# Optimization experiments

Hardware: AMD Instinct MI355X
Metric: run time of the kernel (lower is better)

The kernel has to match this reference:

```python
import jax
import jax.numpy as jnp
from jax import lax
import numpy as np


D_MODEL = 2048
BATCH = 8
SEQ = 2048
DEPTH = 2

MEM_LEN = 256
D_FF = 5632
EPS = 1e-6
N_BRANCH = 3

SGU_GROUPS = 4
SGU_GROUP_DIM = D_MODEL // 8
SGU_WIDTH = SGU_GROUPS * SGU_GROUP_DIM
SGU_CHUNK = 128

FOX_HEADS = 8
FOX_HEAD_DIM = D_MODEL // 16
FOX_WIDTH = FOX_HEADS * FOX_HEAD_DIM
FOX_BLOCK = 128

GLA_HEADS = 4
GLA_DK = D_MODEL // 16
GLA_DV = D_MODEL // 8
GLA_KW = GLA_HEADS * GLA_DK
GLA_VW = GLA_HEADS * GLA_DV
GLA_GATE_RANK = 16
GLA_GATE_TAU = 16.0
GLA_CHUNK = 64

XA_HEADS = 4
XA_HEAD_DIM = D_MODEL // 16
XA_WIDTH = XA_HEADS * XA_HEAD_DIM

N_IN = (2 * SGU_WIDTH + 3 * FOX_WIDTH + FOX_HEADS + 2 * GLA_KW + GLA_VW
        + GLA_GATE_RANK + GLA_VW + N_BRANCH * D_MODEL)


def _in_widths():
    return (SGU_WIDTH, SGU_WIDTH,
            FOX_WIDTH, FOX_WIDTH, FOX_WIDTH, FOX_HEADS,
            GLA_KW, GLA_KW, GLA_VW, GLA_GATE_RANK,
            GLA_VW,
            N_BRANCH * D_MODEL)


def _split_cols(z, widths):
    idx = [int(i) for i in np.cumsum(widths)[:-1]]
    return jnp.split(z, idx, axis=-1)


def rms_norm(x, g):
    xf = x.astype(jnp.float32)
    y = xf * lax.rsqrt(jnp.mean(xf * xf, axis=-1, keepdims=True) + EPS)
    return (y * g.astype(jnp.float32)).astype(x.dtype)


def layer_norm(x, g, b):
    xf = x.astype(jnp.float32)
    mu = jnp.mean(xf, axis=-1, keepdims=True)
    xc = xf - mu
    var = jnp.mean(xc * xc, axis=-1, keepdims=True)
    y = xc * lax.rsqrt(var + EPS) * g.astype(jnp.float32) + b.astype(jnp.float32)
    return y.astype(x.dtype)


def swiglu_ffn(x, w_in, w_out):
    gate, up = jnp.split(x @ w_in, 2, axis=-1)
    return (jax.nn.silu(gate) * up) @ w_out


def sgu_branch(u, v, ln_g, ln_b, w_s, b_s):
    B, S, _ = u.shape
    n_chunks = S // SGU_CHUNK
    u = jax.nn.gelu(u)
    v = jax.nn.gelu(v)
    v = layer_norm(v.reshape(B, S, SGU_GROUPS, SGU_GROUP_DIM), ln_g, ln_b)
    v = v.reshape(B, n_chunks, SGU_CHUNK, SGU_GROUPS, SGU_GROUP_DIM)
    causal = jnp.tril(jnp.ones((SGU_CHUNK, SGU_CHUNK), dtype=bool))
    w = jnp.where(causal[None], w_s, jnp.zeros_like(w_s))
    mixed = jnp.einsum('gts,bnsgc->bntgc', w, v) + jnp.swapaxes(b_s, 0, 1)[:, :, None]
    return u * mixed.reshape(B, S, SGU_WIDTH)


def fox_branch(q, k, v, f_logit, b_f):
    B, S, _ = q.shape
    H, Dh = FOX_HEADS, FOX_HEAD_DIM
    q = q.reshape(B, S, H, Dh).transpose(0, 2, 1, 3) * (Dh ** -0.5)
    k = k.reshape(B, S, H, Dh).transpose(0, 2, 1, 3)
    v = v.reshape(B, S, H, Dh).transpose(0, 2, 1, 3)
    log_f = jax.nn.log_sigmoid((f_logit + b_f).astype(jnp.float32))
    cum = jnp.cumsum(log_f, axis=1).transpose(0, 2, 1)
    outs = []
    for i in range(S // FOX_BLOCK):
        lo = i * FOX_BLOCK
        hi = lo + FOX_BLOCK
        logits = jnp.einsum('bhtd,bhsd->bhts', q[:, :, lo:hi], k[:, :, :hi]).astype(jnp.float32)
        logits = logits + cum[:, :, lo:hi, None] - cum[:, :, None, :hi]
        causal = (lo + jnp.arange(FOX_BLOCK))[:, None] >= jnp.arange(hi)[None, :]
        logits = jnp.where(causal, logits, -jnp.inf)
        p = jax.nn.softmax(logits, axis=-1).astype(v.dtype)
        outs.append(jnp.einsum('bhts,bhsd->bhtd', p, v[:, :, :hi]))
    o = jnp.concatenate(outs, axis=2)
    return o.transpose(0, 2, 1, 3).reshape(B, S, FOX_WIDTH)


def gla_branch(q, k, v, a_low, r, w_gate, b_gate, o_norm):
    B, S, _ = q.shape
    H, dk, dv, C = GLA_HEADS, GLA_DK, GLA_DV, GLA_CHUNK
    n = S // C
    dt = v.dtype
    f32 = jnp.float32
    g = jax.nn.log_sigmoid((a_low @ w_gate + b_gate).astype(f32)) / GLA_GATE_TAU

    def chunks(t, d):
        return t.astype(f32).reshape(B, n, C, H, d).transpose(0, 1, 3, 2, 4)

    qc = chunks(q, dk) * (dk ** -0.5)
    kc = chunks(k, dk)
    vc = chunks(v, dv)
    bc = jnp.cumsum(chunks(g, dk), axis=3)
    b_last = bc[:, :, :, -1:, :]
    b_ref = bc[:, :, :, C // 2:C // 2 + 1, :]
    causal = jnp.tril(jnp.ones((C, C), dtype=bool))
    att = jnp.einsum('bnhtd,bnhsd->bnhts', qc * jnp.exp(bc - b_ref), kc * jnp.exp(b_ref - bc))
    att = jnp.where(causal, att, 0.0)
    o_intra = jnp.einsum('bnhts,bnhsv->bnhtv', att, vc)
    upd = jnp.einsum('bnhsd,bnhsv->bnhdv', kc * jnp.exp(b_last - bc), vc)
    decay = jnp.swapaxes(jnp.exp(b_last), -1, -2)

    def step(state, inp):
        dec, u_n = inp
        return dec * state + u_n, state

    init = jnp.zeros((B, H, dk, dv), f32)
    _, s_prev = lax.scan(step, init, (jnp.moveaxis(decay, 1, 0), jnp.moveaxis(upd, 1, 0)))
    s_prev = jnp.moveaxis(s_prev, 0, 1)
    o_inter = jnp.einsum('bnhtd,bnhdv->bnhtv', qc * jnp.exp(bc), s_prev)
    o = (o_intra + o_inter).transpose(0, 1, 3, 2, 4).reshape(B, S, H, dv)
    o = rms_norm(o, o_norm).reshape(B, S, GLA_VW).astype(dt)
    return o * jax.nn.silu(r)


def cross_attention(n, m, w_q, w_kv, w_o):
    B, S, _ = n.shape
    M = m.shape[1]
    q = (n @ w_q).reshape(B, S, XA_HEADS, XA_HEAD_DIM) * (XA_HEAD_DIM ** -0.5)
    k, v = jnp.split(m @ w_kv, 2, axis=-1)
    k = k.reshape(B, M, XA_HEADS, XA_HEAD_DIM)
    v = v.reshape(B, M, XA_HEADS, XA_HEAD_DIM)
    logits = jnp.einsum('bthd,bmhd->bhtm', q, k).astype(jnp.float32)
    p = jax.nn.softmax(logits, axis=-1).astype(v.dtype)
    o = jnp.einsum('bhtm,bmhd->bthd', p, v).reshape(B, S, XA_WIDTH)
    return o @ w_o


def setup_inputs(seed: int = 0) -> dict:
    key = jax.random.key(seed)
    ks = iter(jax.random.split(key, 48))
    L, D = DEPTH, D_MODEL

    def nrm(shape, scale):
        return scale * jax.random.normal(next(ks), shape, jnp.float32)

    def gain(shape):
        return 1.0 + 0.02 * jax.random.normal(next(ks), shape, jnp.float32)

    return {
        'x': nrm((BATCH, SEQ, D), 1.0),
        'mem': nrm((BATCH, MEM_LEN, D), 1.0),
        'ffn1_norm': gain((L, D)),
        'ffn1_w_in': nrm((L, D, 2 * D_FF), D ** -0.5),
        'ffn1_w_out': nrm((L, D_FF, D), D_FF ** -0.5),
        'mix_norm': gain((L, D)),
        'w_in': nrm((L, D, N_IN), D ** -0.5),
        'sgu_ln_g': gain((L, SGU_GROUPS, SGU_GROUP_DIM)),
        'sgu_ln_b': nrm((L, SGU_GROUPS, SGU_GROUP_DIM), 0.02),
        'sgu_w_s': nrm((L, SGU_GROUPS, SGU_CHUNK, SGU_CHUNK), SGU_CHUNK ** -0.5),
        'sgu_b_s': gain((L, SGU_GROUPS, SGU_CHUNK)),
        'fox_b_f': 2.0 + nrm((L, FOX_HEADS), 0.5),
        'gla_w_gate': nrm((L, GLA_GATE_RANK, GLA_KW), GLA_GATE_RANK ** -0.5),
        'gla_b_gate': nrm((L, GLA_KW), 0.01),
        'gla_o_norm': gain((L, GLA_HEADS, GLA_DV)),
        'w_branch_a': nrm((L, SGU_WIDTH, D), SGU_WIDTH ** -0.5),
        'w_branch_b': nrm((L, FOX_WIDTH, D), FOX_WIDTH ** -0.5),
        'w_branch_c': nrm((L, GLA_VW, D), GLA_VW ** -0.5),
        'w_out': nrm((L, D, D), D ** -0.5),
        'xa_norm': gain((L, D)),
        'mem_norm': gain((L, D)),
        'xa_w_q': nrm((L, D, XA_WIDTH), D ** -0.5),
        'xa_w_kv': nrm((L, D, 2 * XA_WIDTH), D ** -0.5),
        'xa_w_o': nrm((L, XA_WIDTH, D), XA_WIDTH ** -0.5),
        'ffn2_norm': gain((L, D)),
        'ffn2_w_in': nrm((L, D, 2 * D_FF), D ** -0.5),
        'ffn2_w_out': nrm((L, D_FF, D), D_FF ** -0.5),
        'final_norm': gain((D,)),
    }


def reference(x, mem, ffn1_norm, ffn1_w_in, ffn1_w_out, mix_norm, w_in,
              sgu_ln_g, sgu_ln_b, sgu_w_s, sgu_b_s, fox_b_f,
              gla_w_gate, gla_b_gate, gla_o_norm,
              w_branch_a, w_branch_b, w_branch_c, w_out,
              xa_norm, mem_norm, xa_w_q, xa_w_kv, xa_w_o,
              ffn2_norm, ffn2_w_in, ffn2_w_out, final_norm):
    h = x
    for l in range(DEPTH):
        h = h + 0.5 * swiglu_ffn(rms_norm(h, ffn1_norm[l]), ffn1_w_in[l], ffn1_w_out[l])

        n = rms_norm(h, mix_norm[l])
        (su, sv, fq, fk, fv, ff, gq, gk, gv, ga, gr, gates) = _split_cols(n @ w_in[l], _in_widths())
        y_a = sgu_branch(su, sv, sgu_ln_g[l], sgu_ln_b[l], sgu_w_s[l], sgu_b_s[l]) @ w_branch_a[l]
        y_b = fox_branch(fq, fk, fv, ff, fox_b_f[l]) @ w_branch_b[l]
        y_c = gla_branch(gq, gk, gv, ga, gr, gla_w_gate[l], gla_b_gate[l], gla_o_norm[l]) @ w_branch_c[l]
        g_a, g_b, g_c = jnp.split(jax.nn.sigmoid(gates), N_BRANCH, axis=-1)
        h = h + (g_a * y_a + g_b * y_b + g_c * y_c) @ w_out[l]

        h = h + cross_attention(rms_norm(h, xa_norm[l]), rms_norm(mem, mem_norm[l]),
                                xa_w_q[l], xa_w_kv[l], xa_w_o[l])

        h = h + 0.5 * swiglu_ffn(rms_norm(h, ffn2_norm[l]), ffn2_w_in[l], ffn2_w_out[l])
    return rms_norm(h, final_norm)
```

## Files before the change

### kernel.hip

```cpp
#include <hip/hip_runtime.h>
#include <hip/hip_cooperative_groups.h>
#include <cstdio>
#include <cstdint>
namespace cg = cooperative_groups;

#ifndef MK_LAUNCHES
#define MK_LAUNCHES 1
#endif

#define LAS __attribute__((address_space(3)))
typedef unsigned short bf16_t;
typedef short bf16x8 __attribute__((ext_vector_type(8)));
typedef float f32x4 __attribute__((ext_vector_type(4)));
typedef unsigned u32x4 __attribute__((ext_vector_type(4)));
typedef unsigned u32x2 __attribute__((ext_vector_type(2)));

constexpr int T = 16384, D = 2048, DFF = 5632, SEQ = 2048, NB = 8, MEMT = 2048  ;
constexpr int NINP = 14592;
constexpr float EPS = 1e-6f;
constexpr float LOG2E = 1.4426950408889634f, LN2 = 0.6931471805599453f;
constexpr int NTHREADS = 512;
constexpr int LDS_BYTES = 133120;
constexpr int MISC_OFF = 131072;

// ... 3 lines not shown
                 W_OUT = W_BC + SZ_BR, W_XQ = W_OUT + SZ_WOUT, W_XKV = W_XQ + SZ_XQ, W_XO = W_XKV + SZ_XKV, W_FFN2_IN = W_XO + SZ_XO, W_FFN2_OUT = W_FFN2_IN + SZ_FFN_IN,
                 W_END = W_FFN2_OUT + SZ_FFN_OUT;
constexpr size_t WS_CTL = W_END;
constexpr size_t CTL_BAR = 4096;
constexpr size_t CTL_SSQ = 4096 + 16384;
constexpr size_t CTL_BYTES = CTL_SSQ + (size_t)9 * T * 8;
constexpr size_t WS_SSQM = WS_CTL + CTL_BYTES;
constexpr size_t WS_HB = WS_SSQM + 16384;
constexpr size_t WS_MB = WS_HB + (size_t)T * D * 2;
constexpr size_t WS_MEMB = WS_MB + (size_t)T * D * 2;
constexpr size_t WS_KV = WS_MEMB + (size_t)MEMT * D * 2;
constexpr size_t WS_LOGF = WS_KV + (size_t)MEMT * 1024 * 2;
constexpr size_t WS_GA = WS_LOGF + (size_t)T * 8 * 4;
constexpr size_t WS_Z = WS_GA + (size_t)T * 16 * 4;
constexpr size_t Z_U = WS_Z, Z_FQ = Z_U + (size_t)T * 1024 * 2, Z_GR = Z_FQ + (size_t)T * 1024 * 2, Z_GATES = Z_GR + (size_t)T * 1024 * 2,
                 Z_V = Z_GATES + (size_t)T * 6144 * 2, Z_FK = Z_V + (size_t)T * 1024 * 2, Z_FV = Z_FK + (size_t)T * 1024 * 2, Z_GQ = Z_FV + (size_t)T * 1024 * 2,
                 Z_GK = Z_GQ + (size_t)T * 512 * 2, Z_GV = Z_GK + (size_t)T * 512 * 2, Z_END = Z_GV + (size_t)T * 1024 * 2;
constexpr size_t WS_MA = Z_GQ;
constexpr size_t WS_ACT = WS_Z;
constexpr size_t WS_XQB = WS_Z, WS_XOB = WS_Z + (size_t)T * 512 * 2;
constexpr size_t WS_OI = WS_MB;
constexpr size_t WS_UC = Z_END;
constexpr size_t WS_M32 = WS_UC;
constexpr size_t WS_QDF = WS_UC + (size_t)1024 * 32768 * 4;
constexpr size_t WS_DEC = WS_QDF + (size_t)1024 * 8192 * 2;
constexpr size_t WS_END = WS_DEC + (size_t)1024 * 128 * 4;
static_assert(WS_MA + (size_t)T * D * 2 <= Z_END && WS_ACT + (size_t)T * DFF * 2 <= Z_END, "aliases fit");
static_assert(WS_CTL % 256 == 0 && WS_HB % 256 == 0 && WS_Z % 256 == 0, "alignment");

typedef float f32x2_t __attribute__((ext_vector_type(2)));
typedef __bf16 bf16x2_t __attribute__((ext_vector_type(2)));
__device__ __forceinline__ unsigned cvt_pk_bf16(float lo, float hi) { const f32x2_t v = {lo, hi}; const bf16x2_t b = __builtin_convertvector(v, bf16x2_t); return __builtin_bit_cast(unsigned, b); }
__device__ __forceinline__ float bflo(unsigned u) { return __builtin_bit_cast(float, u << 16); }
__device__ __forceinline__ float bfhi(unsigned u) { return __builtin_bit_cast(float, u & 0xffff0000u); }
__device__ __forceinline__ float bf2f(bf16_t b) { return __builtin_bit_cast(float, ((unsigned)b) << 16); }
__device__ __forceinline__ bf16_t f2bf(float f) { return (bf16_t)(cvt_pk_bf16(f, 0.f) & 0xffffu); }
__device__ __forceinline__ float fexp2(float x) { return __builtin_amdgcn_exp2f(x); }
__device__ __forceinline__ float flog2(float x) { return __builtin_amdgcn_logf(x); }
__device__ __forceinline__ float frcp(float x) { return __builtin_amdgcn_rcpf(x); }
__device__ __forceinline__ float frsq(float x) { return __builtin_amdgcn_rsqf(x); }
__device__ __forceinline__ float sigmoidf_(float x) { return frcp(1.f + fexp2(-x * LOG2E)); }
__device__ __forceinline__ float siluf_(float x) { return x * sigmoidf_(x); }
__device__ __forceinline__ float gelu_tanh(float x) { const float u = x + 0.044715f * x * x * x; return x * frcp(1.f + fexp2(-2.3022082f * u)); }
__device__ __forceinline__ float logsigmoidf_(float x) { return fminf(x, 0.f) - LN2 * flog2(1.f + fexp2(-fabsf(x) * LOG2E)); }
typedef float f32x2 __attribute__((ext_vector_type(2)));
__device__ __forceinline__ f32x2 exp2_2(f32x2 t) { f32x2 e; e.x = fexp2(t.x); e.y = fexp2(t.y); return e; }
__device__ __forceinline__ f32x2 rcp_2(f32x2 d) { f32x2 r; r.x = frcp(d.x); r.y = frcp(d.y); return r; }
__device__ __forceinline__ f32x2 swiglu2(f32x2 g, f32x2 u, float na, float rs2) { const f32x2 r = rcp_2(exp2_2(g * na) + 1.0f); return (g * u) * (r * rs2); }
__device__ __forceinline__ f32x2 sigmoid2(f32x2 x, float na) { return rcp_2(exp2_2(x * na) + 1.0f); }
__device__ __forceinline__ f32x2 gelu2(f32x2 x, float rs) { const f32x2 v = x * rs; const f32x2 w = v * (v * v * 0.044715f + 1.0f); return v * rcp_2(exp2_2(w * -2.3022082f) + 1.0f); }
typedef unsigned long long u64;
__device__ __forceinline__ float rstd_of(u64 ssq) { return frsq((float)ssq * (1.0f / (2048.0f * 16777216.0f)) + EPS); }
__device__ __forceinline__ u64 ssq_fix(float s) { return (u64)__float2ull_rn(s * 16777216.0f); }

namespace pg8 {
constexpr int BM = 256, BK = 64, HALF = 128, HTB = HALF * BK * 2, STAGE_BYTES = 8 * HTB, NXCD = 8, WGM = 8;
__host__ __device__ __forceinline__ int lds_byte(int r, int c) { const int st = (r >> 4) * 2 + (c >> 5), rr = r & 15, cc = c & 31, ob = rr * 64 + cc * 2; return st * 1024 + (ob ^ (((ob >> 9) & 1) << 5)); }
__host__ __device__ __forceinline__ void stage_rc(int b, int& R, int& C) { const int st = b / 1024, sb = b % 1024, swz = sb ^ (((sb >> 9) & 1) << 5); R = (st >> 1) * 16 + swz / 64; C = (st & 1) * 32 + (swz % 64) / 2; }
__host__ __device__ __forceinline__ int perm32(int rho) { const int n = rho >> 4, i = rho & 15; return 8 * (i >> 2) + 4 * n + (i & 3); }

struct Unit { int pm, pn; };
struct Gemm { const bf16_t* A; const bf16_t* Bt; int M, N, K; };

struct StaticOrder {
    int nM, nN, nwg, G, c;
    __device__ void init(int M, int N, int G_, int c_) { nM = M / BM; nN = N / BM; nwg = nM * nN; G = G_; c = c_; }
    __device__ bool next(int i, Unit& u) const {
        const long L = (long)i * G + c; if (L >= nwg) return false;
        int wgid = (int)L; { const int q = nwg / NXCD, r = nwg % NXCD, xcd = wgid % NXCD, off = wgid / NXCD; wgid = (xcd < r ? xcd * (q + 1) : r * (q + 1) + (xcd - r) * q) + off; }
        const int nig = WGM * nN, gid = wgid / nig, fm = gid * WGM, gsz = (nM - fm) < WGM ? (nM - fm) : WGM;
        u.pm = fm + ((wgid % nig) % gsz); u.pn = (wgid % nig) / gsz; return true;
    }
};
// ... 101 lines not shown
        if constexpr (ALIGN_EPI) { if (wr == 1) PG8_BAR; }
    }
    PG8_WAIT_V(0);
    if constexpr (!ALIGN_EPI) { if (wr == 0) PG8_BAR; }
    PG8_BAR;
#undef PG8_SA
#undef PG8_SB
#undef PG8_STAGE
#undef PG8_LDA
#undef PG8_LDB
#undef PG8_MMA
#undef PG8_WAIT_V
#undef PG8_WAIT_L
#undef PG8_BAR
#undef PG8_SCHED
}

typedef f32x4 Acc[2][2][4][2];

struct EpiSwiGLU {
    bf16_t* O; const u64* ssq;
    __device__ __forceinline__ void operator()(const Acc& acc, const Unit& u, int wr, int wc, int fr, int fq) const {
        const int row0 = u.pm * BM + wr * 64 + fr, col0 = u.pn * 128 + wc * 32 + 8 * fq;
        float rsv[2][4];
#pragma unroll
        for (int ai = 0; ai < 2; ++ai)
#pragma unroll
            for (int m = 0; m < 4; ++m) rsv[ai][m] = rstd_of(ssq[row0 + ai * HALF + m * 16]);
#pragma unroll
        for (int ai = 0; ai < 2; ++ai)
#pragma unroll
            for (int m = 0; m < 4; ++m) {
                asm volatile("" ::: "memory");
                const int r = row0 + ai * HALF + m * 16; const float rs = rsv[ai][m]; const float na = -rs * LOG2E, rs2 = rs * rs;
                const f32x4 g0 = acc[ai][0][m][0], g1 = acc[ai][0][m][1], u0 = acc[ai][1][m][0], u1 = acc[ai][1][m][1];
                const f32x2 oa = swiglu2((f32x2){g0[0], g0[1]}, (f32x2){u0[0], u0[1]}, na, rs2), ob = swiglu2((f32x2){g0[2], g0[3]}, (f32x2){u0[2], u0[3]}, na, rs2);
                const f32x2 oc = swiglu2((f32x2){g1[0], g1[1]}, (f32x2){u1[0], u1[1]}, na, rs2), od = swiglu2((f32x2){g1[2], g1[3]}, (f32x2){u1[2], u1[3]}, na, rs2);
                u32x4 w; w.x = cvt_pk_bf16(oa.x, oa.y); w.y = cvt_pk_bf16(ob.x, ob.y); w.z = cvt_pk_bf16(oc.x, oc.y); w.w = cvt_pk_bf16(od.x, od.y);
                *(u32x4*)(O + (size_t)r * DFF + col0) = w;
            }
    }
};

struct EpiResid {
    const float* Hsrc; float* Hdst; bf16_t* HB; u64* ssq_out; int dry;
    __device__ __forceinline__ void operator()(const Acc& acc, const Unit& u, int wr, int wc, int fr, int fq) const {
        const int row0 = u.pm * BM + wr * 64 + fr, col0 = u.pn * BM + wc * 32 + 8 * fq;
#pragma unroll
        for (int ai = 0; ai < 2; ++ai)
#pragma unroll
            for (int m = 0; m < 4; ++m) {
                if ((m & 1) == 0) asm volatile("" ::: "memory");
                const int r = row0 + ai * HALF + m * 16; float part = 0.f;
#pragma unroll
                for (int bj = 0; bj < 2; ++bj) {
                    const size_t off = (size_t)r * D + col0 + bj * HALF;
                    const f32x4 h0 = *(const f32x4*)(Hsrc + off), h1 = *(const f32x4*)(Hsrc + off + 4);
                    const f32x4 v0 = h0 + acc[ai][bj][m][0], v1 = h1 + acc[ai][bj][m][1];
                    if (!dry) { *(f32x4*)(Hdst + off) = v0; *(f32x4*)(Hdst + off + 4) = v1; }
                    u32x4 w; w.x = cvt_pk_bf16(v0[0], v0[1]); w.y = cvt_pk_bf16(v0[2], v0[3]); w.z = cvt_pk_bf16(v1[0], v1[1]); w.w = cvt_pk_bf16(v1[2], v1[3]);
                    if (!dry) *(u32x4*)(HB + off) = w;
                    part += v0[0] * v0[0] + v0[1] * v0[1] + v0[2] * v0[2] + v0[3] * v0[3] + v1[0] * v1[0] + v1[1] * v1[1] + v1[2] * v1[2] + v1[3] * v1[3];
                }
                part += __shfl_xor(part, 16); part += __shfl_xor(part, 32);
                if (fq == 0 && !dry) atomicAdd(ssq_out + r, ssq_fix(part));
            }
    }
};

struct EpiRowScale {
    bf16_t* O; int ldc; const u64* ssq;
    __device__ __forceinline__ void operator()(const Acc& acc, const Unit& u, int wr, int wc, int fr, int fq) const {
        const int row0 = u.pm * BM + wr * 64 + fr, col0 = u.pn * BM + wc * 32 + 8 * fq;
        float rsv[2][4];
#pragma unroll
        for (int ai = 0; ai < 2; ++ai)
#pragma unroll
            for (int m = 0; m < 4; ++m) rsv[ai][m] = rstd_of(ssq[row0 + ai * HALF + m * 16]);
#pragma unroll
        for (int ai = 0; ai < 2; ++ai)
#pragma unroll
            for (int m = 0; m < 4; ++m) {
                asm volatile("" ::: "memory");
                const int r = row0 + ai * HALF + m * 16; const float rs = rsv[ai][m];
#pragma unroll
                for (int bj = 0; bj < 2; ++bj) {
                    const f32x4 v0 = acc[ai][bj][m][0] * rs, v1 = acc[ai][bj][m][1] * rs;
                    u32x4 w; w.x = cvt_pk_bf16(v0[0], v0[1]); w.y = cvt_pk_bf16(v0[2], v0[3]); w.z = cvt_pk_bf16(v1[0], v1[1]); w.w = cvt_pk_bf16(v1[2], v1[3]);
                    *(u32x4*)(O + (size_t)r * ldc + col0 + bj * HALF) = w;
                }
            }
    }
};

struct EpiWin {
    unsigned char* ws; const u64* ssq;
    __device__ __forceinline__ void operator()(const Acc& acc, const Unit& u, int wr, int wc, int fr, int fq) const {
        const int pn = u.pn; const int row0 = u.pm * BM + wr * 64 + fr;
        bf16_t* base; int ldc, colt, act = 0;
        if (pn < 4) { base = (bf16_t*)(ws + Z_U); ldc = 1024; colt = pn * 256; act = 1; }
        else if (pn < 8) { base = (bf16_t*)(ws + Z_V); ldc = 1024; colt = (pn - 4) * 256; act = 1; }
        else if (pn < 12) { base = (bf16_t*)(ws + Z_FQ); ldc = 1024; colt = (pn - 8) * 256; }
        else if (pn < 16) { base = (bf16_t*)(ws + Z_FK); ldc = 1024; colt = (pn - 12) * 256; }
        else if (pn < 20) { base = (bf16_t*)(ws + Z_FV); ldc = 1024; colt = (pn - 16) * 256; }
        else if (pn < 22) { base = (bf16_t*)(ws + Z_GQ); ldc = 512; colt = (pn - 20) * 256; }
        else if (pn < 24) { base = (bf16_t*)(ws + Z_GK); ldc = 512; colt = (pn - 22) * 256; }
        else if (pn < 28) { base = (bf16_t*)(ws + Z_GV); ldc = 1024; colt = (pn - 24) * 256; }
        else if (pn < 32) { base = (bf16_t*)(ws + Z_GR); ldc = 1024; colt = (pn - 28) * 256; }
        else { base = (bf16_t*)(ws + Z_GATES); ldc = 6144; colt = (pn - 32) * 256; act = 2; }
        const int col0 = colt + wc * 32 + 8 * fq;
        float rsv[2][4];
#pragma unroll
        for (int ai = 0; ai < 2; ++ai)
#pragma unroll
            for (int m = 0; m < 4; ++m) rsv[ai][m] = rstd_of(ssq[row0 + ai * HALF + m * 16]);
#pragma unroll
        for (int ai = 0; ai < 2; ++ai)
#pragma unroll
            for (int m = 0; m < 4; ++m) {
                asm volatile("" ::: "memory");
                const int r = row0 + ai * HALF + m * 16; const float rs = rsv[ai][m];
#pragma unroll
                for (int bj = 0; bj < 2; ++bj) {
                    const f32x4 x0 = acc[ai][bj][m][0], x1 = acc[ai][bj][m][1];
                    f32x2 a, b, c, d;
                    if (act == 1) { a = gelu2((f32x2){x0[0], x0[1]}, rs); b = gelu2((f32x2){x0[2], x0[3]}, rs); c = gelu2((f32x2){x1[0], x1[1]}, rs); d = gelu2((f32x2){x1[2], x1[3]}, rs); }
                    else if (act == 2) { const float na = -rs * LOG2E; a = sigmoid2((f32x2){x0[0], x0[1]}, na); b = sigmoid2((f32x2){x0[2], x0[3]}, na); c = sigmoid2((f32x2){x1[0], x1[1]}, na); d = sigmoid2((f32x2){x1[2], x1[3]}, na); }
                    else { a = (f32x2){x0[0], x0[1]} * rs; b = (f32x2){x0[2], x0[3]} * rs; c = (f32x2){x1[0], x1[1]} * rs; d = (f32x2){x1[2], x1[3]} * rs; }
                    u32x4 w; w.x = cvt_pk_bf16(a.x, a.y); w.y = cvt_pk_bf16(b.x, b.y); w.z = cvt_pk_bf16(c.x, c.y); w.w = cvt_pk_bf16(d.x, d.y);
                    *(u32x4*)(base + (size_t)r * ldc + col0 + bj * HALF) = w;
                }
            }
    }
};

struct EpiBranch {
    const bf16_t* gates; float* M32; bf16_t* MB; bf16_t* MA; int br;
    __device__ __forceinline__ void operator()(const Acc& acc, const Unit& u, int wr, int wc, int fr, int fq) const {
        const int row0 = u.pm * BM + wr * 64 + fr, col0 = u.pn * BM + wc * 32 + 8 * fq;
#pragma unroll
        for (int ai = 0; ai < 2; ++ai)
#pragma unroll
            for (int m = 0; m < 4; ++m) {
                if ((m & 1) == 0) asm volatile("" ::: "memory");
                const int r = row0 + ai * HALF + m * 16;
#pragma unroll
                for (int bj = 0; bj < 2; ++bj) {
                    const int c = col0 + bj * HALF; const size_t off = (size_t)r * D + c;
                    const u32x4 gw = *(const u32x4*)(gates + (size_t)r * 6144 + br * D + c);
                    f32x4 v0, v1;
                    v0[0] = acc[ai][bj][m][0][0] * bflo(gw.x); v0[1] = acc[ai][bj][m][0][1] * bfhi(gw.x); v0[2] = acc[ai][bj][m][0][2] * bflo(gw.y); v0[3] = acc[ai][bj][m][0][3] * bfhi(gw.y);
                    v1[0] = acc[ai][bj][m][1][0] * bflo(gw.z); v1[1] = acc[ai][bj][m][1][1] * bfhi(gw.z); v1[2] = acc[ai][bj][m][1][2] * bflo(gw.w); v1[3] = acc[ai][bj][m][1][3] * bfhi(gw.w);
                    if (br == 1) { const u32x4 ma = *(const u32x4*)(MA + off);
                        v0[0] += bflo(ma.x); v0[1] += bfhi(ma.x); v0[2] += bflo(ma.y); v0[3] += bfhi(ma.y); v1[0] += bflo(ma.z); v1[1] += bfhi(ma.z); v1[2] += bflo(ma.w); v1[3] += bfhi(ma.w); }
                    if (br == 2) { v0 += *(const f32x4*)(M32 + off); v1 += *(const f32x4*)(M32 + off + 4); }
                    if (br == 1) { *(f32x4*)(M32 + off) = v0; *(f32x4*)(M32 + off + 4) = v1; }
                    else { u32x4 w; w.x = cvt_pk_bf16(v0[0], v0[1]); w.y = cvt_pk_bf16(v0[2], v0[3]); w.z = cvt_pk_bf16(v1[0], v1[1]); w.w = cvt_pk_bf16(v1[2], v1[3]);
                        *(u32x4*)((br == 0 ? MA : MB) + off) = w; }
                }
            }
    }
};
}

__device__ __forceinline__ f32x4 mfma16(bf16x8 a, bf16x8 b, f32x4 c) { return __builtin_amdgcn_mfma_f32_16x16x32_bf16(a, b, c, 0, 0, 0); }
__device__ __forceinline__ bf16x8 mk8(unsigned a, unsigned b, unsigned c, unsigned d) { u32x4 v; v.x = a; v.y = b; v.z = c; v.w = d; return __builtin_bit_cast(bf16x8, v); }
__device__ __forceinline__ float wave_sum(float v) {
#pragma unroll
    for (int d = 1; d < 64; d <<= 1) v += __shfl_xor(v, d);
    return v;
}

template <int KIND> __device__ __forceinline__ int map_col(int n, float& sc) {
    sc = 1.f;
    if (KIND == 0) return n;
    if (KIND == 1) { const int pn = n >> 8, r = n & 255; return (r < 128) ? (pn * 128 + r) : (DFF + pn * 128 + (r - 128)); }
    if (n < 2048) return n;
    if (n < 3072) { sc = 0.08838834764831845f * LOG2E; return n; }
    if (n < 5120) return n;
    if (n < 5632) { sc = 0.08838834764831845f; return 5128 + (n - 5120); }
    if (n < 6144) return 5640 + (n - 5632);
// ... 22 lines not shown
        f32x4 v[8];
#pragma unroll
        for (int i = 0; i < 8; ++i) v[i] = (src >= 0) ? *(const f32x4*)(W + (size_t)(k0 + i * 8 + kk) * Nsrc + src) : (f32x4){0.f, 0.f, 0.f, 0.f};
#pragma unroll
        for (int i = 0; i < 8; ++i) {
            const int k = i * 8 + kk; const float gs = sc * (gain ? gain[k0 + k] : 1.f);
            LAS unsigned* p = (LAS unsigned*)(tl + k * 258 + n4);
            p[0] = cvt_pk_bf16(v[i][0] * gs, v[i][1] * gs); p[1] = cvt_pk_bf16(v[i][2] * gs, v[i][3] * gs);
        }
        __syncthreads();
#pragma unroll
        for (int i = 0; i < 4; ++i) {
            const int ch = i * 512 + tid, n = ch >> 3, kc = (ch & 7) * 8;
            const LAS bf16_t* q = tl + kc * 258 + n;
            u32x4 d;
            d.x = (unsigned)q[0 * 258] | ((unsigned)q[1 * 258] << 16); d.y = (unsigned)q[2 * 258] | ((unsigned)q[3 * 258] << 16);
            d.z = (unsigned)q[4 * 258] | ((unsigned)q[5 * 258] << 16); d.w = (unsigned)q[6 * 258] | ((unsigned)q[7 * 258] << 16);
            *(u32x4*)(Bt + (size_t)(n0 + n) * K + k0 + kc) = d;
        }
        __syncthreads();
    }
}

__device__ __forceinline__ void rows_to_bf16(const float* X, bf16_t* XB, u64* ssq, int rows, int gw, int nw) {
    int tid_ = threadIdx.x; asm volatile("" : "+v"(tid_)); asm volatile("" : "+v"(gw));
    const int lane = tid_ & 63;
    for (int r = gw; r < rows; r += nw) {
        const float* xr = X + (size_t)r * D; bf16_t* br = XB + (size_t)r * D; float ss = 0.f;
#pragma unroll
        for (int i = 0; i < 8; ++i) {
            const f32x4 v = *(const f32x4*)(xr + (i * 64 + lane) * 4);
            ss += v[0] * v[0] + v[1] * v[1] + v[2] * v[2] + v[3] * v[3];
            u32x2 w; w.x = cvt_pk_bf16(v[0], v[1]); w.y = cvt_pk_bf16(v[2], v[3]);
            *(u32x2*)(br + (i * 64 + lane) * 4) = w;
        }
        ss = wave_sum(ss);
        if (lane == 0) ssq[r] = ssq_fix(ss);
    }
}

__device__ __forceinline__ void narrow_cols_unit(LAS unsigned char* lds, int rb, const bf16_t* HB, const bf16_t* Btn, const u64* ssq, const float* b_f, float* LOGF, float* GA) {
    int tid_ = threadIdx.x; asm volatile("" : "+v"(tid_));
    const int tid = tid_, wid = __builtin_amdgcn_readfirstlane(tid >> 6), lane = tid & 63, fr = lane & 15, fq = lane >> 4, rg = wid & 3, kh = wid >> 2;
    const bf16_t* arow = HB + (size_t)(rb * 64 + rg * 16 + fr) * D + kh * 1024 + fq * 8;
    const bf16_t* b0 = Btn + (size_t)fr * D + kh * 1024 + fq * 8;
    const bf16_t* b1 = Btn + (size_t)(16 + fr) * D + kh * 1024 + fq * 8;
    f32x4 acc0 = (f32x4){0.f, 0.f, 0.f, 0.f}, acc1 = acc0;
#pragma unroll 8
    for (int ks = 0; ks < 32; ++ks) {
        const bf16x8 af = *(const bf16x8*)(arow + ks * 32), bf0 = *(const bf16x8*)(b0 + ks * 32), bf1 = *(const bf16x8*)(b1 + ks * 32);
        acc0 = mfma16(bf0, af, acc0); acc1 = mfma16(bf1, af, acc1);
    }
    LAS f32x4* red = (LAS f32x4*)lds;
    __syncthreads();
    if (kh == 1) { red[(rg * 2 + 0) * 64 + lane] = acc0; red[(rg * 2 + 1) * 64 + lane] = acc1; }
    __syncthreads();
    if (kh == 0) {
// ... 501 lines not shown
#endif
    constexpr int NVP = (PROBE_RPT >= 0) ? 2 : 0;
    for (int vp = ph_lo; vp < ph_hi + NVP; ++vp) {
        int ph = vp; bool dry = false;
        int tid = threadIdx.x; asm volatile("" : "+v"(tid));
        int G = gridDim.x, bx = blockIdx.x; asm volatile("" : "+s"(G), "+s"(bx));
        if (PROBE_RPT >= 0) {
            constexpr int P1 = PROBE_RPT, P2 = NPL + PROBE_RPT;
            if (vp <= P1) { ph = vp; dry = (vp == P1); } else if (vp <= P2 + 1) { ph = vp - 1; dry = (vp == P2 + 1); } else ph = vp - 2;
        }
        KArgs ap = (KArgs)__builtin_amdgcn_kernarg_segment_ptr(); asm volatile("" : "+s"(ap));
#define AIN(i) (ap->in[i])
        unsigned char* ws = ap->ws; float* out = ap->out;
        u64* ssq_all = (u64*)(ws + WS_CTL + CTL_SSQ);
        u64* ssqm = (u64*)(ws + WS_SSQM);
        unsigned* qctr = (unsigned*)(ws + WS_CTL);
        bf16_t* HB = (bf16_t*)(ws + WS_HB); bf16_t* MB = (bf16_t*)(ws + WS_MB); bf16_t* MEMB = (bf16_t*)(ws + WS_MEMB); bf16_t* KVB = (bf16_t*)(ws + WS_KV);
        bf16_t* ACT = (bf16_t*)(ws + WS_ACT); bf16_t* XQB = (bf16_t*)(ws + WS_XQB); bf16_t* XOB = (bf16_t*)(ws + WS_XOB);
        float* M32 = (float*)(ws + WS_M32);
        if (ph == 2 * NPL) {
            const u64* ssq = ssq_all + (size_t)8 * T; const float* fg = AIN(27);
            const int lane = tid & 63, gw = bx * 8 + (tid >> 6), nw = G * 8;
            for (int r = gw; r < T; r += nw) {
                const float rs = rstd_of(ssq[r]); float* hr = out + (size_t)r * D;
#pragma unroll
                for (int i = 0; i < 8; ++i) { const int cidx = (i * 64 + lane) * 4; const f32x4 v = *(const f32x4*)(hr + cidx); const f32x4 gg = *(const f32x4*)(fg + cidx); *(f32x4*)(hr + cidx) = v * rs * gg; }
            }
        } else {
            const int l = ph / NPL, k = ph - l * NPL;
            switch (k) {
#ifndef PH_MASK
#define PH_MASK 0xfff
#endif
            case 0: { if (!(PH_MASK & (1 << 0))) break;
                int base = 0;
                prep_job<1>(lds, AIN(3) + (size_t)l * D * 2 * DFF, D, 2 * DFF, (bf16_t*)(ws + W_FFN1_IN), 2 * DFF, AIN(2) + l * D, 1.f, base, G, bx);
                prep_job<0>(lds, AIN(4) + (size_t)l * DFF * D, DFF, D, (bf16_t*)(ws + W_FFN1_OUT), D, nullptr, 0.5f, base, G, bx);
                prep_job<2>(lds, AIN(6) + (size_t)l * D * 14360, D, 14360, (bf16_t*)(ws + W_IN), NINP, AIN(5) + l * D, 1.f, base, G, bx);
                prep_job<0>(lds, AIN(15) + (size_t)l * 1024 * D, 1024, D, (bf16_t*)(ws + W_BA), D, nullptr, 1.f, base, G, bx);
                prep_job<0>(lds, AIN(16) + (size_t)l * 1024 * D, 1024, D, (bf16_t*)(ws + W_BB), D, nullptr, 1.f, base, G, bx);
                prep_job<0>(lds, AIN(17) + (size_t)l * 1024 * D, 1024, D, (bf16_t*)(ws + W_BC), D, nullptr, 1.f, base, G, bx);
                prep_job<0>(lds, AIN(18) + (size_t)l * D * D, D, D, (bf16_t*)(ws + W_OUT), D, nullptr, 1.f, base, G, bx);
                prep_job<0>(lds, AIN(21) + (size_t)l * D * 512, D, 512, (bf16_t*)(ws + W_XQ), 512, AIN(19) + l * D, 0.08838834764831845f * LOG2E, base, G, bx);
                prep_job<0>(lds, AIN(22) + (size_t)l * D * 1024, D, 1024, (bf16_t*)(ws + W_XKV), 1024, AIN(20) + l * D, 1.f, base, G, bx);
                prep_job<0>(lds, AIN(23) + (size_t)l * 512 * D, 512, D, (bf16_t*)(ws + W_XO), D, nullptr, 1.f, base, G, bx);
                prep_job<1>(lds, AIN(25) + (size_t)l * D * 2 * DFF, D, 2 * DFF, (bf16_t*)(ws + W_FFN2_IN), 2 * DFF, AIN(24) + l * D, 1.f, base, G, bx);
                prep_job<0>(lds, AIN(26) + (size_t)l * DFF * D, DFF, D, (bf16_t*)(ws + W_FFN2_OUT), D, nullptr, 0.5f, base, G, bx);
                if (l == 0) {
                    const int gw = bx * 8 + (tid >> 6), nw = G * 8;
                    rows_to_bf16(AIN(0), HB, ssq_all, T, gw, nw);
                    rows_to_bf16(AIN(1), MEMB, ssqm, MEMT, gw, nw);
                }
            } break;
            case 1: case 11: { if (!(PH_MASK & (1 << 1))) break;
                pg8::Gemm g{HB, (const bf16_t*)(ws + (k == 1 ? W_FFN1_IN : W_FFN2_IN)), T, 2 * DFF, D};
                pg8::StaticOrder S; S.init(T, 2 * DFF, G, bx);
                pg8::EpiSwiGLU E{ACT, ssq_all + (size_t)(4 * l + (k == 1 ? 0 : 3)) * T};
                pg8::gemm_phase(lds, g, S, E);
            } break;
            case 2: case 12: { if (!(PH_MASK & (1 << 2))) break;
                pg8::Gemm g{ACT, (const bf16_t*)(ws + (k == 2 ? W_FFN1_OUT : W_FFN2_OUT)), T, D, DFF};
                pg8::StaticOrder S; S.init(T, D, G, bx);
                pg8::EpiResid E{(l == 0 && k == 2) ? AIN(0) : out, out, HB, ssq_all + (size_t)(4 * l + (k == 2 ? 1 : 4)) * T, (int)dry};
                pg8::gemm_phase(lds, g, S, E);
            } break;
            case 3: { if (!(PH_MASK & (1 << 3))) break;
                pg8::Gemm g{HB, (const bf16_t*)(ws + W_IN), T, NINP - 256, D};
                pg8::StaticOrder S; S.init(T, NINP - 256, G, bx);
                pg8::EpiWin E{ws, ssq_all + (size_t)(4 * l + 1) * T};
                pg8::gemm_phase(lds, g, S, E);
                for (int rb = bx; rb < T / 64; rb += G)
                    narrow_cols_unit(lds, rb, HB, (const bf16_t*)(ws + W_IN) + (size_t)(NINP - 256) * D, ssq_all + (size_t)(4 * l + 1) * T, AIN(11) + l * 8, (float*)(ws + WS_LOGF), (float*)(ws + WS_GA));
            } break;
            case 4: { if (!(PH_MASK & (1 << 4))) break;
                LAS int* slot = (LAS int*)(lds + MISC_OFF);
                for (;;) {
                    const int u = queue_pop(qctr + l + (dry ? 4 : 0), slot);
                    if (u >= 1024 + 512) break;
                    if (u < 1024) {
                        gla_pre_unit(lds, u >> 7, (u >> 5) & 3, u & 31, ws, AIN(12) + (size_t)l * 16 * 512, AIN(13) + l * 512);
                    } else {
                        const int s = u - 1024, g = s & 3, n = (s >> 2) & 15, b = s >> 6;
                        sgu_unit(lds, b, n, g, (const bf16_t*)(ws + Z_V), (bf16_t*)(ws + Z_U), AIN(7) + l * 1024, AIN(8) + l * 1024, AIN(9) + (size_t)l * 4 * 128 * 128, AIN(10) + l * 512, dry);
                    }
                }
            } break;
// ... 6 lines not shown
                    }
                    __syncthreads();
                    LAS int* slot = (LAS int*)(lds + MISC_OFF);
                    for (;;) {
                        const int q = queue_pop(qctr + 2 + l + (dry ? 4 : 0), slot);
                        if (q >= 512) break;
                        const int qb = 7 - (q >> 6), bh = q & 63, b = bh >> 3, h = bh & 7;
                        const size_t rb = (size_t)b * SEQ;
                        bf16_t* FQ = (bf16_t*)(ws + Z_FQ); const bf16_t* FK = (const bf16_t*)(ws + Z_FK); const bf16_t* FV = (const bf16_t*)(ws + Z_FV);
                        attn_unit<true>(lds, FQ + (rb + qb * 256) * 1024 + h * 128, 1024, FK + rb * 1024 + h * 128, FV + rb * 1024 + h * 128, 1024,
                                        FQ + (rb + qb * 256) * 1024 + h * 128, 1024, (qb + 1) * 4, qb * 256, (const float*)(ws + WS_LOGF) + rb * 8 + h, dry);
                    }
                }
            } break;
            case 6: { if (!(PH_MASK & (1 << 6))) break;
                pg8::StaticOrder S; S.init(T, D, G, bx);
                const bf16_t* gates = (const bf16_t*)(ws + Z_GATES);
                { pg8::Gemm g{(const bf16_t*)(ws + Z_FQ), (const bf16_t*)(ws + W_BB), T, D, 1024}; pg8::EpiBranch E{gates, M32, MB, (bf16_t*)(ws + WS_MA), 1}; pg8::gemm_phase(lds, g, S, E); }
                { pg8::Gemm g{(const bf16_t*)(ws + Z_GR), (const bf16_t*)(ws + W_BC), T, D, 1024}; pg8::EpiBranch E{gates, M32, MB, (bf16_t*)(ws + WS_MA), 2}; pg8::gemm_phase(lds, g, S, E); }
            } break;
            case 7: { if (!(PH_MASK & (1 << 7))) break;
                pg8::Gemm g{MB, (const bf16_t*)(ws + W_OUT), T, D, D};
                pg8::StaticOrder S; S.init(T, D, G, bx);
                pg8::EpiResid E{out, out, HB, ssq_all + (size_t)(4 * l + 2) * T, (int)dry};
                pg8::gemm_phase(lds, g, S, E);
            } break;
            case 8: { if (!(PH_MASK & (1 << 8))) break;
                { pg8::Gemm g{HB, (const bf16_t*)(ws + W_XQ), T, 512, D}; pg8::StaticOrder S; S.init(T, 512, G, bx);
                  pg8::EpiRowScale E{XQB, 512, ssq_all + (size_t)(4 * l + 2) * T}; pg8::gemm_phase(lds, g, S, E); }
                { pg8::Gemm g{MEMB, (const bf16_t*)(ws + W_XKV), MEMT, 1024, D}; pg8::StaticOrder S; S.init(MEMT, 1024, G, (bx + G - 128) % G);
                  pg8::EpiRowScale E{KVB, 1024, ssqm}; pg8::gemm_phase(lds, g, S, E); }
            } break;
            case 9: { if (!(PH_MASK & (1 << 9))) break;
                for (int u = bx; u < 256; u += G) {
                    const int qb = u & 7, h = (u >> 3) & 3, b = u >> 5;
                    const size_t rq = (size_t)b * SEQ + qb * 256, rk = (size_t)b * 256;
                    attn_unit<false>(lds, XQB + rq * 512 + h * 128, 512, KVB + rk * 1024 + h * 128, KVB + rk * 1024 + 512 + h * 128, 1024, XOB + rq * 512 + h * 128, 512, 4, 0, nullptr, false);
                }
            } break;
            case 10: { if (!(PH_MASK & (1 << 10))) break;
                pg8::Gemm g{XOB, (const bf16_t*)(ws + W_XO), T, D, 512};
                pg8::StaticOrder S; S.init(T, D, G, bx);
                pg8::EpiResid E{out, out, HB, ssq_all + (size_t)(4 * l + 3) * T, (int)dry};
                pg8::gemm_phase(lds, g, S, E);
            } break;
            default: break;
            }
        }
        if (vp + 1 < ph_hi + NVP) {
            if (vp == ph_lo) cg::this_grid().sync();
            else xcd_barrier((unsigned*)(ws + WS_CTL + CTL_BAR), xb_st, tid == 0, (unsigned)G);
        }
    }
}

extern "C" void kernel_launch(void* const* d_in, const int* in_sizes, int n_in, void* d_out, int out_size, void* d_ws, size_t ws_size, hipStream_t stream) {
    static int grid = 0;
    if (grid == 0) {
        if (n_in != 28 || out_size != T * D || ws_size < WS_END) { fprintf(stderr, "kernel_launch: unexpected shapes (n_in %d, out %d, ws %zu < %zu)\n", n_in, out_size, ws_size, (size_t)WS_END); grid = -1; return; }
        int dev = 0, cus = 0, per_cu = 0;
        hipGetDevice(&dev); hipDeviceGetAttribute(&cus, hipDeviceAttributeMultiprocessorCount, dev);
        if (hipFuncSetAttribute((const void*)fwd_kernel, hipFuncAttributeMaxDynamicSharedMemorySize, LDS_BYTES) != hipSuccess) { fprintf(stderr, "kernel_launch: hipFuncSetAttribute failed\n"); grid = -1; return; }
        if (hipOccupancyMaxActiveBlocksPerMultiprocessor(&per_cu, (const void*)fwd_kernel, NTHREADS, LDS_BYTES) != hipSuccess || per_cu < 1) { fprintf(stderr, "kernel_launch: occupancy query says %d\n", per_cu); per_cu = 1; }
        (void)hipGetLastError();
        grid = cus * 1;
    }
// ... 18 lines not shown
```

Baseline: 7.888 ms.

## Keep residual stream in fp16 and branch accumulator in bf16

Stores the running residual h as an fp16 copy in workspace instead of fp32 in the output buffer. The residual epilogues read and write 2-byte values, and only the final norm writes fp32 output. The branch-mix accumulator M32 also becomes a bf16 buffer, and per-row rstd values are now loaded inside the loop instead of precomputed. This halves residual memory traffic in several GEMM epilogues, but it loses precision in the residual and can overflow fp16 on large activations.

```diff
diff --git a/kernel.hip b/kernel.hip
--- a/kernel.hip
+++ b/kernel.hip
@@ -49,6 +49,7 @@
 constexpr size_t WS_OI = WS_MB;
 constexpr size_t WS_UC = Z_END;
 constexpr size_t WS_M32 = WS_UC;
+constexpr size_t WS_H16 = WS_UC + (size_t)T * D * 2;
 constexpr size_t WS_QDF = WS_UC + (size_t)1024 * 32768 * 4;
 constexpr size_t WS_DEC = WS_QDF + (size_t)1024 * 8192 * 2;
 constexpr size_t WS_END = WS_DEC + (size_t)1024 * 128 * 4;
@@ -76,6 +77,9 @@
 __device__ __forceinline__ f32x2 swiglu2(f32x2 g, f32x2 u, float na, float rs2) { const f32x2 r = rcp_2(exp2_2(g * na) + 1.0f); return (g * u) * (r * rs2); }
 __device__ __forceinline__ f32x2 sigmoid2(f32x2 x, float na) { return rcp_2(exp2_2(x * na) + 1.0f); }
 __device__ __forceinline__ f32x2 gelu2(f32x2 x, float rs) { const f32x2 v = x * rs; const f32x2 w = v * (v * v * 0.044715f + 1.0f); return v * rcp_2(exp2_2(w * -2.3022082f) + 1.0f); }
+typedef _Float16 h16x2_t __attribute__((ext_vector_type(2)));
+__device__ __forceinline__ unsigned cvt_pk_f16(float lo, float hi) { const f32x2 v = {lo, hi}; const h16x2_t h = __builtin_convertvector(v, h16x2_t); return __builtin_bit_cast(unsigned, h); }
+__device__ __forceinline__ f32x2 unpk_f16(unsigned u) { const h16x2_t h = __builtin_bit_cast(h16x2_t, u); return __builtin_convertvector(h, f32x2); }
 typedef unsigned long long u64;
 __device__ __forceinline__ float rstd_of(u64 ssq) { return frsq((float)ssq * (1.0f / (2048.0f * 16777216.0f)) + EPS); }
 __device__ __forceinline__ u64 ssq_fix(float s) { return (u64)__float2ull_rn(s * 16777216.0f); }
@@ -223,17 +227,12 @@
     bf16_t* O; const u64* ssq;
     __device__ __forceinline__ void operator()(const Acc& acc, const Unit& u, int wr, int wc, int fr, int fq) const {
         const int row0 = u.pm * BM + wr * 64 + fr, col0 = u.pn * 128 + wc * 32 + 8 * fq;
-        float rsv[2][4];
-#pragma unroll
-        for (int ai = 0; ai < 2; ++ai)
-#pragma unroll
-            for (int m = 0; m < 4; ++m) rsv[ai][m] = rstd_of(ssq[row0 + ai * HALF + m * 16]);
 #pragma unroll
         for (int ai = 0; ai < 2; ++ai)
 #pragma unroll
             for (int m = 0; m < 4; ++m) {
                 asm volatile("" ::: "memory");
-                const int r = row0 + ai * HALF + m * 16; const float rs = rsv[ai][m]; const float na = -rs * LOG2E, rs2 = rs * rs;
+                const int r = row0 + ai * HALF + m * 16; const float rs = rstd_of(ssq[r]); const float na = -rs * LOG2E, rs2 = rs * rs;
                 const f32x4 g0 = acc[ai][0][m][0], g1 = acc[ai][0][m][1], u0 = acc[ai][1][m][0], u1 = acc[ai][1][m][1];
                 const f32x2 oa = swiglu2((f32x2){g0[0], g0[1]}, (f32x2){u0[0], u0[1]}, na, rs2), ob = swiglu2((f32x2){g0[2], g0[3]}, (f32x2){u0[2], u0[3]}, na, rs2);
                 const f32x2 oc = swiglu2((f32x2){g1[0], g1[1]}, (f32x2){u1[0], u1[1]}, na, rs2), od = swiglu2((f32x2){g1[2], g1[3]}, (f32x2){u1[2], u1[3]}, na, rs2);
@@ -244,23 +243,26 @@
 };
 
 struct EpiResid {
-    const float* Hsrc; float* Hdst; bf16_t* HB; u64* ssq_out; int dry;
+    bf16_t* HB; bf16_t* H16; u64* ssq_out; int dry;
     __device__ __forceinline__ void operator()(const Acc& acc, const Unit& u, int wr, int wc, int fr, int fq) const {
         const int row0 = u.pm * BM + wr * 64 + fr, col0 = u.pn * BM + wc * 32 + 8 * fq;
 #pragma unroll
         for (int ai = 0; ai < 2; ++ai)
 #pragma unroll
             for (int m = 0; m < 4; ++m) {
-                if ((m & 1) == 0) asm volatile("" ::: "memory");
+                asm volatile("" ::: "memory");
                 const int r = row0 + ai * HALF + m * 16; float part = 0.f;
 #pragma unroll
                 for (int bj = 0; bj < 2; ++bj) {
                     const size_t off = (size_t)r * D + col0 + bj * HALF;
-                    const f32x4 h0 = *(const f32x4*)(Hsrc + off), h1 = *(const f32x4*)(Hsrc + off + 4);
-                    const f32x4 v0 = h0 + acc[ai][bj][m][0], v1 = h1 + acc[ai][bj][m][1];
-                    if (!dry) { *(f32x4*)(Hdst + off) = v0; *(f32x4*)(Hdst + off + 4) = v1; }
+                    const u32x4 hw = *(const u32x4*)(H16 + off);
+                    const f32x2 a = unpk_f16(hw.x), b2 = unpk_f16(hw.y), c = unpk_f16(hw.z), d = unpk_f16(hw.w);
+                    f32x4 v0, v1;
+                    v0[0] = a.x + acc[ai][bj][m][0][0]; v0[1] = a.y + acc[ai][bj][m][0][1]; v0[2] = b2.x + acc[ai][bj][m][0][2]; v0[3] = b2.y + acc[ai][bj][m][0][3];
+                    v1[0] = c.x + acc[ai][bj][m][1][0]; v1[1] = c.y + acc[ai][bj][m][1][1]; v1[2] = d.x + acc[ai][bj][m][1][2]; v1[3] = d.y + acc[ai][bj][m][1][3];
                     u32x4 w; w.x = cvt_pk_bf16(v0[0], v0[1]); w.y = cvt_pk_bf16(v0[2], v0[3]); w.z = cvt_pk_bf16(v1[0], v1[1]); w.w = cvt_pk_bf16(v1[2], v1[3]);
-                    if (!dry) *(u32x4*)(HB + off) = w;
+                    u32x4 hq; hq.x = cvt_pk_f16(v0[0], v0[1]); hq.y = cvt_pk_f16(v0[2], v0[3]); hq.z = cvt_pk_f16(v1[0], v1[1]); hq.w = cvt_pk_f16(v1[2], v1[3]);
+                    if (!dry) { *(u32x4*)(HB + off) = w; *(u32x4*)(H16 + off) = hq; }
                     part += v0[0] * v0[0] + v0[1] * v0[1] + v0[2] * v0[2] + v0[3] * v0[3] + v1[0] * v1[0] + v1[1] * v1[1] + v1[2] * v1[2] + v1[3] * v1[3];
                 }
                 part += __shfl_xor(part, 16); part += __shfl_xor(part, 32);
@@ -273,17 +275,12 @@
     bf16_t* O; int ldc; const u64* ssq;
     __device__ __forceinline__ void operator()(const Acc& acc, const Unit& u, int wr, int wc, int fr, int fq) const {
         const int row0 = u.pm * BM + wr * 64 + fr, col0 = u.pn * BM + wc * 32 + 8 * fq;
-        float rsv[2][4];
-#pragma unroll
-        for (int ai = 0; ai < 2; ++ai)
-#pragma unroll
-            for (int m = 0; m < 4; ++m) rsv[ai][m] = rstd_of(ssq[row0 + ai * HALF + m * 16]);
 #pragma unroll
         for (int ai = 0; ai < 2; ++ai)
 #pragma unroll
             for (int m = 0; m < 4; ++m) {
                 asm volatile("" ::: "memory");
-                const int r = row0 + ai * HALF + m * 16; const float rs = rsv[ai][m];
+                const int r = row0 + ai * HALF + m * 16; const float rs = rstd_of(ssq[r]);
 #pragma unroll
                 for (int bj = 0; bj < 2; ++bj) {
                     const f32x4 v0 = acc[ai][bj][m][0] * rs, v1 = acc[ai][bj][m][1] * rs;
@@ -310,17 +307,12 @@
         else if (pn < 32) { base = (bf16_t*)(ws + Z_GR); ldc = 1024; colt = (pn - 28) * 256; }
         else { base = (bf16_t*)(ws + Z_GATES); ldc = 6144; colt = (pn - 32) * 256; act = 2; }
         const int col0 = colt + wc * 32 + 8 * fq;
-        float rsv[2][4];
-#pragma unroll
-        for (int ai = 0; ai < 2; ++ai)
-#pragma unroll
-            for (int m = 0; m < 4; ++m) rsv[ai][m] = rstd_of(ssq[row0 + ai * HALF + m * 16]);
 #pragma unroll
         for (int ai = 0; ai < 2; ++ai)
 #pragma unroll
             for (int m = 0; m < 4; ++m) {
                 asm volatile("" ::: "memory");
-                const int r = row0 + ai * HALF + m * 16; const float rs = rsv[ai][m];
+                const int r = row0 + ai * HALF + m * 16; const float rs = rstd_of(ssq[r]);
 #pragma unroll
                 for (int bj = 0; bj < 2; ++bj) {
                     const f32x4 x0 = acc[ai][bj][m][0], x1 = acc[ai][bj][m][1];
@@ -339,11 +331,13 @@
     const bf16_t* gates; float* M32; bf16_t* MB; bf16_t* MA; int br;
     __device__ __forceinline__ void operator()(const Acc& acc, const Unit& u, int wr, int wc, int fr, int fq) const {
         const int row0 = u.pm * BM + wr * 64 + fr, col0 = u.pn * BM + wc * 32 + 8 * fq;
+        bf16_t* M16 = (bf16_t*)M32;
+        const bf16_t* prev = (br == 1) ? MA : M16; bf16_t* dst = (br == 0) ? MA : (br == 1) ? M16 : MB;
 #pragma unroll
         for (int ai = 0; ai < 2; ++ai)
 #pragma unroll
             for (int m = 0; m < 4; ++m) {
-                if ((m & 1) == 0) asm volatile("" ::: "memory");
+                asm volatile("" ::: "memory");
                 const int r = row0 + ai * HALF + m * 16;
 #pragma unroll
                 for (int bj = 0; bj < 2; ++bj) {
@@ -352,12 +346,10 @@
                     f32x4 v0, v1;
                     v0[0] = acc[ai][bj][m][0][0] * bflo(gw.x); v0[1] = acc[ai][bj][m][0][1] * bfhi(gw.x); v0[2] = acc[ai][bj][m][0][2] * bflo(gw.y); v0[3] = acc[ai][bj][m][0][3] * bfhi(gw.y);
                     v1[0] = acc[ai][bj][m][1][0] * bflo(gw.z); v1[1] = acc[ai][bj][m][1][1] * bfhi(gw.z); v1[2] = acc[ai][bj][m][1][2] * bflo(gw.w); v1[3] = acc[ai][bj][m][1][3] * bfhi(gw.w);
-                    if (br == 1) { const u32x4 ma = *(const u32x4*)(MA + off);
+                    if (br > 0) { const u32x4 ma = *(const u32x4*)(prev + off);
                         v0[0] += bflo(ma.x); v0[1] += bfhi(ma.x); v0[2] += bflo(ma.y); v0[3] += bfhi(ma.y); v1[0] += bflo(ma.z); v1[1] += bfhi(ma.z); v1[2] += bflo(ma.w); v1[3] += bfhi(ma.w); }
-                    if (br == 2) { v0 += *(const f32x4*)(M32 + off); v1 += *(const f32x4*)(M32 + off + 4); }
-                    if (br == 1) { *(f32x4*)(M32 + off) = v0; *(f32x4*)(M32 + off + 4) = v1; }
-                    else { u32x4 w; w.x = cvt_pk_bf16(v0[0], v0[1]); w.y = cvt_pk_bf16(v0[2], v0[3]); w.z = cvt_pk_bf16(v1[0], v1[1]); w.w = cvt_pk_bf16(v1[2], v1[3]);
-                        *(u32x4*)((br == 0 ? MA : MB) + off) = w; }
+                    u32x4 w; w.x = cvt_pk_bf16(v0[0], v0[1]); w.y = cvt_pk_bf16(v0[2], v0[3]); w.z = cvt_pk_bf16(v1[0], v1[1]); w.w = cvt_pk_bf16(v1[2], v1[3]);
+                    *(u32x4*)(dst + off) = w;
                 }
             }
     }
@@ -426,7 +418,7 @@
     }
 }
 
-__device__ __forceinline__ void rows_to_bf16(const float* X, bf16_t* XB, u64* ssq, int rows, int gw, int nw) {
+__device__ __forceinline__ void rows_to_bf16(const float* X, bf16_t* XB, bf16_t* X16, u64* ssq, int rows, int gw, int nw) {
     int tid_ = threadIdx.x; asm volatile("" : "+v"(tid_)); asm volatile("" : "+v"(gw));
     const int lane = tid_ & 63;
     for (int r = gw; r < rows; r += nw) {
@@ -437,6 +429,7 @@
             ss += v[0] * v[0] + v[1] * v[1] + v[2] * v[2] + v[3] * v[3];
             u32x2 w; w.x = cvt_pk_bf16(v[0], v[1]); w.y = cvt_pk_bf16(v[2], v[3]);
             *(u32x2*)(br + (i * 64 + lane) * 4) = w;
+            if (X16) { u32x2 hq; hq.x = cvt_pk_f16(v[0], v[1]); hq.y = cvt_pk_f16(v[2], v[3]); *(u32x2*)(X16 + (size_t)r * D + (i * 64 + lane) * 4) = hq; }
         }
         ss = wave_sum(ss);
         if (lane == 0) ssq[r] = ssq_fix(ss);
@@ -984,9 +977,10 @@
             const u64* ssq = ssq_all + (size_t)8 * T; const float* fg = AIN(27);
             const int lane = tid & 63, gw = bx * 8 + (tid >> 6), nw = G * 8;
             for (int r = gw; r < T; r += nw) {
-                const float rs = rstd_of(ssq[r]); float* hr = out + (size_t)r * D;
-#pragma unroll
-                for (int i = 0; i < 8; ++i) { const int cidx = (i * 64 + lane) * 4; const f32x4 v = *(const f32x4*)(hr + cidx); const f32x4 gg = *(const f32x4*)(fg + cidx); *(f32x4*)(hr + cidx) = v * rs * gg; }
+                const float rs = rstd_of(ssq[r]); const bf16_t* hr = (const bf16_t*)(ws + WS_H16) + (size_t)r * D; float* orow = out + (size_t)r * D;
+#pragma unroll
+                for (int i = 0; i < 8; ++i) { const int cidx = (i * 64 + lane) * 4; const u32x2 hw = *(const u32x2*)(hr + cidx); const f32x4 gg = *(const f32x4*)(fg + cidx);
+                    const f32x2 a2 = unpk_f16(hw.x), b2 = unpk_f16(hw.y); f32x4 v; v[0] = a2.x; v[1] = a2.y; v[2] = b2.x; v[3] = b2.y; *(f32x4*)(orow + cidx) = v * rs * gg; }
             }
         } else {
             const int l = ph / NPL, k = ph - l * NPL;
@@ -1010,8 +1004,8 @@
                 prep_job<0>(lds, AIN(26) + (size_t)l * DFF * D, DFF, D, (bf16_t*)(ws + W_FFN2_OUT), D, nullptr, 0.5f, base, G, bx);
                 if (l == 0) {
                     const int gw = bx * 8 + (tid >> 6), nw = G * 8;
-                    rows_to_bf16(AIN(0), HB, ssq_all, T, gw, nw);
-                    rows_to_bf16(AIN(1), MEMB, ssqm, MEMT, gw, nw);
+                    rows_to_bf16(AIN(0), HB, (bf16_t*)(ws + WS_H16), ssq_all, T, gw, nw);
+                    rows_to_bf16(AIN(1), MEMB, nullptr, ssqm, MEMT, gw, nw);
                 }
             } break;
             case 1: case 11: { if (!(PH_MASK & (1 << 1))) break;
@@ -1023,7 +1017,7 @@
             case 2: case 12: { if (!(PH_MASK & (1 << 2))) break;
                 pg8::Gemm g{ACT, (const bf16_t*)(ws + (k == 2 ? W_FFN1_OUT : W_FFN2_OUT)), T, D, DFF};
                 pg8::StaticOrder S; S.init(T, D, G, bx);
-                pg8::EpiResid E{(l == 0 && k == 2) ? AIN(0) : out, out, HB, ssq_all + (size_t)(4 * l + (k == 2 ? 1 : 4)) * T, (int)dry};
+                pg8::EpiResid E{HB, (bf16_t*)(ws + WS_H16), ssq_all + (size_t)(4 * l + (k == 2 ? 1 : 4)) * T, (int)dry};
                 pg8::gemm_phase(lds, g, S, E);
             } break;
             case 3: { if (!(PH_MASK & (1 << 3))) break;
@@ -1076,7 +1070,7 @@
             case 7: { if (!(PH_MASK & (1 << 7))) break;
                 pg8::Gemm g{MB, (const bf16_t*)(ws + W_OUT), T, D, D};
                 pg8::StaticOrder S; S.init(T, D, G, bx);
-                pg8::EpiResid E{out, out, HB, ssq_all + (size_t)(4 * l + 2) * T, (int)dry};
+                pg8::EpiResid E{HB, (bf16_t*)(ws + WS_H16), ssq_all + (size_t)(4 * l + 2) * T, (int)dry};
                 pg8::gemm_phase(lds, g, S, E);
             } break;
             case 8: { if (!(PH_MASK & (1 << 8))) break;
@@ -1095,7 +1089,7 @@
             case 10: { if (!(PH_MASK & (1 << 10))) break;
                 pg8::Gemm g{XOB, (const bf16_t*)(ws + W_XO), T, D, 512};
                 pg8::StaticOrder S; S.init(T, D, G, bx);
-                pg8::EpiResid E{out, out, HB, ssq_all + (size_t)(4 * l + 3) * T, (int)dry};
+                pg8::EpiResid E{HB, (bf16_t*)(ws + WS_H16), ssq_all + (size_t)(4 * l + 3) * T, (int)dry};
                 pg8::gemm_phase(lds, g, S, E);
             } break;
             default: break;
```

New measurement: 7.641 ms. -3.1%, faster.
